# Optimization experiments

Hardware: AMD Instinct MI355X
Metric: run time of the kernel (lower is better)

Reference implementation:

```python
import jax, jax.numpy as jnp
from jax import lax
import numpy as np

D_MODEL = 2048
BATCH = 2
SEQ = 4096
DEPTH = 2
DEC_BATCH = 8
DEC_SEQ = 4096

D_FF = 5632
NORM_EPS = 1e-6

ATT_GROUPS = ((128, 1), (512, 4), (2048, 16))
N_ATT_GROUPS = 3
ATT_HEADS = 4
ATT_HEAD_DIM = 128
ATT_OUT_WIDTH = ATT_HEADS * ATT_HEAD_DIM
ATT_QKV_WIDTH = N_ATT_GROUPS * ATT_OUT_WIDTH

RET_HEADS = 4
RET_DK = 128
RET_DV = 256
RET_CHUNK = 128
RET_QK_WIDTH = RET_HEADS * RET_DK
RET_V_WIDTH = RET_HEADS * RET_DV
RET_NORM_EPS = 1e-5

RWKV_HEADS = 8
RWKV_N = 64
RWKV_WIDTH = RWKV_HEADS * RWKV_N
RWKV_DECAY_RANK = 64
RWKV_A_RANK = 64
RWKV_GATE_RANK = 128
RWKV_CONV = 3
RWKV_CONV_CH = 3 * RWKV_WIDTH + 2 * RWKV_DECAY_RANK + 2 * RWKV_A_RANK + RWKV_GATE_RANK
RWKV_NORM_EPS = 64e-5

N_BRANCH = 3
IN_SPLITS = (ATT_QKV_WIDTH, ATT_QKV_WIDTH, ATT_QKV_WIDTH, RET_QK_WIDTH, RET_QK_WIDTH, RET_V_WIDTH, RET_V_WIDTH, RWKV_CONV_CH, N_BRANCH * D_MODEL)
D_IN = 15744


def _offsets(sizes):
    out, acc = [], 0
    for n in sizes[:-1]:
        acc += n
        out.append(acc)
    return out


def _rms_norm(x, gain):
    x32 = x.astype(jnp.float32)
    y = x32 * lax.rsqrt(jnp.mean(x32 * x32, axis=-1, keepdims=True) + NORM_EPS)
    return (y * gain.astype(jnp.float32)).astype(x.dtype)


def _head_norm(y, gain, eps):
    mu = jnp.mean(y, axis=-1, keepdims=True)
    var = jnp.mean(jnp.square(y - mu), axis=-1, keepdims=True)
    return (y - mu) * lax.rsqrt(var + eps) * gain.astype(jnp.float32)


def _swiglu(x, w_gate, w_up, w_down):
    return (jax.nn.silu(x @ w_gate) * (x @ w_up)) @ w_down


def _alibi_slopes():
    n = N_ATT_GROUPS * ATT_HEADS
    return jnp.asarray(np.power(np.float32(2.0), -8.0 * np.arange(1, n + 1, dtype=np.float32) / n), jnp.float32)


def _dilated_group_attention(q, k, v, window, dilation, slopes):
    b, s, h, dh = q.shape
    half = window // (2 * dilation)
    blk = half
    sub_len = s // dilation
    nb = -(-sub_len // blk)
    lp = nb * blk

    def to_phase(t):
        t = t.reshape(b, sub_len, dilation, h, dh).transpose(0, 2, 1, 3, 4)
        t = jnp.pad(t, ((0, 0), (0, 0), (0, lp - sub_len), (0, 0), (0, 0)))
        return t.reshape(b, dilation, nb, blk, h, dh)

    def band(t):
        tp = jnp.pad(t, ((0, 0), (0, 0), (1, 1), (0, 0), (0, 0), (0, 0)))
        return jnp.concatenate([tp[:, :, :-2], tp[:, :, 1:-1], tp[:, :, 2:]], axis=3)

    qb = to_phase(q)
    kband = band(to_phase(k))
    vband = band(to_phase(v))
    scores = jnp.einsum('bpnqhd,bpnkhd->bpnhqk', qb, kband, preferred_element_type=jnp.float32) * (dh ** -0.5)
    qi = jnp.arange(blk)[:, None]
    kj = jnp.arange(3 * blk)[None, :]
    rel = kj - blk - qi
    key_idx = jnp.arange(nb)[:, None, None] * blk + (kj - blk)[None]
    valid = (jnp.abs(rel)[None] <= half) & (key_idx >= 0) & (key_idx < sub_len)
    dist = (dilation * jnp.abs(rel)).astype(jnp.float32)
    bias = -slopes[:, None, None] * dist[None]
    scores = jnp.where(valid[None, None, :, None], scores + bias[None, None, None], -jnp.inf)
    lse = jax.nn.logsumexp(scores, axis=-1)
    probs = jnp.exp(scores - lse[..., None])
    out = jnp.einsum('bpnhqk,bpnkhd->bpnqhd', probs.astype(v.dtype), vband, preferred_element_type=jnp.float32)

    def from_phase(t):
        t = t.reshape((b, dilation, lp) + t.shape[4:])[:, :, :sub_len]
        t = jnp.swapaxes(t, 1, 2)
        return t.reshape((b, s) + t.shape[3:])

    return from_phase(out), from_phase(jnp.swapaxes(lse, 3, 4))


def _dilated_attention(q, k, v):
    slopes = _alibi_slopes()
    outs, lses = [], []
    for g, (window, dilation) in enumerate(ATT_GROUPS):
        o, l = _dilated_group_attention(q[:, :, g], k[:, :, g], v[:, :, g], window, dilation, slopes[g * ATT_HEADS:(g + 1) * ATT_HEADS])
        outs.append(o)
        lses.append(l)
    weights = jax.nn.softmax(jnp.stack(lses, axis=0), axis=0)
    return jnp.einsum('gbsh,gbshd->bshd', weights, jnp.stack(outs, axis=0))


def _retention(q, k, v, decay_logit):
    b, s, h, dk = q.shape
    dv = v.shape[-1]
    c = RET_CHUNK
    nc = s // c
    f32 = jnp.float32

    def both(t):
        t = t.astype(f32)
        return jnp.stack([t, t[:, ::-1]], axis=0).reshape(2, b, nc, c, h, t.shape[-1])

    qd, kd, vd = both(q), both(k * (dk ** -0.5)), both(v)
    log_g = jax.nn.log_sigmoid(decay_logit.astype(f32))
    pos = jnp.arange(c, dtype=f32)
    diff = pos[:, None] - pos[None, :]
    dmat = jnp.where(diff >= 0, jnp.exp(jnp.maximum(diff, 0.0)[None, None] * log_g[:, :, None, None]), 0.0)
    scores = jnp.einsum('zbnihd,zbnjhd->zbnhij', qd, kd) * dmat[:, None, None]
    inner = jnp.einsum('zbnhij,zbnjhe->zbnihe', scores, vd)
    zeta = jnp.exp((c - 1 - pos)[None, :, None] * log_g[:, None, :])
    xi = jnp.exp((pos + 1)[None, :, None] * log_g[:, None, :])
    chunk_kv = jnp.einsum('zbnjhd,zbnjhe,zjh->nzbhde', kd, vd, zeta)
    g_chunk = jnp.exp(c * log_g)[:, None, :, None, None]

    def step(state, kv):
        return g_chunk * state + kv, state

    _, prev = lax.scan(step, jnp.zeros((2, b, h, dk, dv), f32), chunk_kv)
    cross = jnp.einsum('zbnihd,nzbhde->zbnihe', qd, prev) * xi[:, None, None, :, :, None]
    ret = (inner + cross).reshape(2, b, s, h, dv)
    return ret[0] + ret[1][:, ::-1]


def _rwkv7(feats, p):
    b, s, _ = feats.shape
    f32 = jnp.float32
    dtype = feats.dtype
    feats = lax.conv_general_dilated(feats, p['rwkv_conv'][:, None, :].astype(dtype), window_strides=(1,), padding=((RWKV_CONV // 2, RWKV_CONV // 2),), dimension_numbers=('NWC', 'WIO', 'NWC'), feature_group_count=RWKV_CONV_CH)
    r, k, v, w_lo, a_lo, g_lo = jnp.split(feats, _offsets((RWKV_WIDTH, RWKV_WIDTH, RWKV_WIDTH, 2 * RWKV_DECAY_RANK, 2 * RWKV_A_RANK, RWKV_GATE_RANK)), axis=-1)
    w_lo = w_lo.reshape(b, s, 2, RWKV_DECAY_RANK).astype(f32)
    a_lo = a_lo.reshape(b, s, 2, RWKV_A_RANK).astype(f32)
    logw = -jax.nn.softplus(-(p['rwkv_w0'].astype(f32) + jnp.einsum('bszr,zrc->bszc', jnp.tanh(w_lo), p['rwkv_w2'].astype(f32)))) - 0.5
    decay = jnp.exp(-jnp.exp(logw))
    a = jax.nn.sigmoid(p['rwkv_a0'].astype(f32) + jnp.einsum('bszr,zrc->bszc', a_lo, p['rwkv_a2'].astype(f32)))
    g = jax.nn.sigmoid(g_lo.astype(f32)) @ p['rwkv_g2'].astype(f32)

    def heads(t):
        return t.reshape(t.shape[:-1] + (RWKV_HEADS, RWKV_N))

    k32 = k.astype(f32)
    kk = heads(k32 * p['rwkv_k_k'].astype(f32))
    kk = kk * lax.rsqrt(jnp.sum(kk * kk, axis=-1, keepdims=True) + 1e-12)
    k_dir = heads(k32[:, :, None, :] * (1.0 + (a - 1.0) * p['rwkv_k_a'].astype(f32)))
    r_h = heads(r.astype(f32))
    v_h = heads(v.astype(f32))

    def per_dir(t):
        t = jnp.transpose(t, (1, 2, 0, 3, 4))
        return jnp.stack([t[:, 0], t[::-1, 1]], axis=1)

    def shared(t):
        t = jnp.swapaxes(t, 0, 1)
        return jnp.stack([t, t[::-1]], axis=1)

    xs = (per_dir(heads(decay)), per_dir(k_dir), shared(v_h), shared(r_h), shared(kk), per_dir(heads(a)))

    def step(state, inp):
        w_t, k_t, v_t, r_t, kk_t, a_t = inp
        sa = jnp.einsum('zbhvk,zbhk->zbhv', state, -kk_t)
        state = state * w_t[..., None, :] + sa[..., :, None] * (kk_t * a_t)[..., None, :] + v_t[..., :, None] * k_t[..., None, :]
        return state, jnp.einsum('zbhvk,zbhk->zbhv', state, r_t)

    _, ys = lax.scan(step, jnp.zeros((2, b, RWKV_HEADS, RWKV_N, RWKV_N), f32), xs)
    y = jnp.swapaxes(ys[:, 0] + ys[::-1, 1], 0, 1)
    y = _head_norm(y, heads(p['rwkv_ln_w']), RWKV_NORM_EPS) + heads(p['rwkv_ln_b'].astype(f32))
    bonus = jnp.sum(r_h[:, :, None] * k_dir * p['rwkv_r_k'].astype(f32), axis=-1, keepdims=True)
    y = y + jnp.sum(bonus, axis=2) * v_h
    return (y.reshape(b, s, RWKV_WIDTH) * g).astype(dtype)


def _encoder_layer(x, p):
    b, s, _ = x.shape
    f32 = jnp.float32
    x = x + 0.5 * _swiglu(_rms_norm(x, p['ffn1_norm']), p['ffn1_w_gate'], p['ffn1_w_up'], p['ffn1_w_down'])
    u = _rms_norm(x, p['mix_norm'])
    proj = u @ p['w_in']
    aq, ak, av, rq, rk, rv, rg, cfeat, gate_logits = jnp.split(proj, _offsets(IN_SPLITS), axis=-1)
    att_shape = (b, s, N_ATT_GROUPS, ATT_HEADS, ATT_HEAD_DIM)
    y_a = _dilated_attention(aq.reshape(att_shape), ak.reshape(att_shape), av.reshape(att_shape))
    y_a = y_a.reshape(b, s, ATT_OUT_WIDTH).astype(x.dtype)
    ret = _retention(rq.reshape(b, s, RET_HEADS, RET_DK), rk.reshape(b, s, RET_HEADS, RET_DK), rv.reshape(b, s, RET_HEADS, RET_DV), p['ret_decay_logit'])
    y_b = (jax.nn.silu(rg.astype(f32)) * _head_norm(ret, p['ret_norm'], RET_NORM_EPS).reshape(b, s, RET_V_WIDTH)).astype(x.dtype)
    y_c = _rwkv7(cfeat, p)
    gates = jax.nn.sigmoid(gate_logits.reshape(b, s, N_BRANCH, D_MODEL))
    merged = (gates[:, :, 0] * (y_a @ p['w_branch_a']) + gates[:, :, 1] * (y_b @ p['w_branch_b']) + gates[:, :, 2] * (y_c @ p['w_branch_c']))
    x = x + merged @ p['w_out']
    x = x + 0.5 * _swiglu(_rms_norm(x, p['ffn2_norm']), p['ffn2_w_gate'], p['ffn2_w_up'], p['ffn2_w_down'])
    return x


def setup_inputs(seed: int = 0) -> dict:
    key = jax.random.key(seed)
    ks = iter(jax.random.split(key, 40))
    f32 = jnp.float32

    def nrm(shape, scale):
        return scale * jax.random.normal(next(ks), shape, f32)

    def gain(shape):
        return 1.0 + 0.02 * jax.random.normal(next(ks), shape, f32)

    ret_base = jnp.log(jnp.power(2.0, 5.0 + jnp.arange(RET_HEADS, dtype=f32)) - 1.0)
    conv_base = jnp.array([0.25, 0.5, 0.25], f32)[None, :, None]
# ... rest of the reference not shown
```

## Files before the change

### kernel.hip

```cpp
#include <hip/hip_runtime.h>
#include <cstdio>
#include <cstdint>

#ifndef MK_PER_PHASE_LAUNCH
#define MK_PER_PHASE_LAUNCH 0
#endif
#ifndef MK_REP_SCAN
#define MK_REP_SCAN 1
#endif
#ifndef MK_REP_ATT
#define MK_REP_ATT 1
#endif
#ifndef MK_REP_RET
#define MK_REP_RET 1
#endif
#ifndef MK_REP_EW
#define MK_REP_EW 1
#endif
#ifndef MK_REP_UP
#define MK_REP_UP 1
#endif
#ifndef MK_PROBE_RESID
#define MK_PROBE_RESID 0
#endif
// ... 217 lines not shown
            PG8_LDA(At, 0, 1); PG8_STAGE(PG8_SB(0, 0), b2, vb2, qb2); PG8_STAGE(PG8_SB(0, 1), b2 + hb2, vb2, qb2); PG8_STAGE(PG8_SA(0, 0), a2, va2, qa2); \
            WV; PG8_WAIT_L(0); PG8_BAR; PG8_MMA(1, 0, At, B0); PG8_MMA(1, 1, At, B1); PG8_BAR; PG8_SCHED; \
              \
            PG8_LDB(B0, 1, 0); PG8_LDB(B1, 1, 1); PG8_SCHED; PG8_LDA(At, 1, 0); PG8_STAGE(PG8_SA(0, 1), a2 + ha2, va2, qa2); \
            PG8_WAIT_V(8); PG8_WAIT_L(0); PG8_BAR; PG8_MMA(0, 0, At, B0); PG8_MMA(0, 1, At, B1); PG8_BAR; PG8_SCHED; \
              \
            PG8_LDA(At, 1, 1); PG8_STAGE(PG8_SB(1, 0), b3, vb2, qb2); PG8_STAGE(PG8_SB(1, 1), b3 + hb2, vb2, qb2); PG8_STAGE(PG8_SA(1, 0), a3, va2, qa2); \
            PG8_WAIT_V(8); PG8_WAIT_L(0); PG8_BAR; PG8_MMA(1, 0, At, B0); PG8_MMA(1, 1, At, B1); PG8_BAR; PG8_SCHED; } while (0)
        { const int t = 0; PG8_KITER(PG8_WAIT_VP()); }
        for (int t = 2; t < nt; t += 2) PG8_KITER(PG8_WAIT_V(8));
#undef PG8_KITER
        if (wr == 0) PG8_BAR;
        { const int l2 = lane_id(); int fr2 = l2 & 15, fq2 = l2 >> 4; asm volatile("" : "+v"(fr2), "+v"(fq2)); E(acc, cur, wr, wc, fr2, fq2); }
        if (!has_next) break;
#pragma unroll
        for (int a = 0; a < 2; ++a)
#pragma unroll
            for (int b = 0; b < 2; ++b)
#pragma unroll
                for (int m = 0; m < 4; ++m)
#pragma unroll
                    for (int n = 0; n < 2; ++n) acc[a][b][m][n] = (f32x4){0.f, 0.f, 0.f, 0.f};
        cA = nA; cB = nB; vA = nvA; vB = nvB; qA = nqA; qB = nqB; ++ui;
        { int u2 = ui; asm volatile("" : "+s"(u2)); (void)S.next(u2, cur); }
        if (wr == 1) PG8_BAR;
    }
    PG8_WAIT_V(0);
    PG8_BAR;
#undef hA
#undef hB
#undef PG8_SA
#undef PG8_SB
#undef PG8_STAGE
#undef PG8_LDA
#undef PG8_LDB
#undef PG8_MMA
#undef PG8_WAIT_V
#undef PG8_WAIT_VP
#undef PG8_WAIT_L
#undef PG8_BAR
#undef PG8_SCHED
}
}
using pg8::UnitG;

constexpr size_t MiB = 1u << 20;
constexpr size_t WS_CTL = 0, CTL_ZERO_BYTES = 1 * MiB;
// ... 139 lines not shown
        }
    }
}
__device__ __forceinline__ void phase_final_norm(const Frame& F, const bf16* x, const float* gain, float* out) {
    for (int m = F.gw; m < T; m += F.NGW) {
        const v4u* xr = (const v4u*)(x + (size_t)m * D) + F.lane;
        v4u v[4]; float s = 0.f;
#pragma unroll
        for (int j = 0; j < 4; ++j) v[j] = xr[64 * j];
#pragma unroll
        for (int j = 0; j < 4; ++j)
#pragma unroll
            for (int q = 0; q < 4; ++q) { const float a = bf_lo(v[j][q]), b = bf_hi(v[j][q]); s += a * a + b * b; }
        const float rstd = 1.0f / sqrtf(wave_sum(s) * (1.0f / D) + 1e-6f);
        const f32x4* gr = (const f32x4*)gain + 2 * F.lane; f32x4* o = (f32x4*)(out + (size_t)m * D) + 2 * F.lane;
#pragma unroll
        for (int j = 0; j < 4; ++j) { const f32x4 g0 = gr[128 * j], g1 = gr[128 * j + 1]; const v4u w = v[j];
            f32x4 o0, o1; o0.x = bf_lo(w.x) * rstd * g0.x; o0.y = bf_hi(w.x) * rstd * g0.y; o0.z = bf_lo(w.y) * rstd * g0.z; o0.w = bf_hi(w.y) * rstd * g0.w;
            o1.x = bf_lo(w.z) * rstd * g1.x; o1.y = bf_hi(w.z) * rstd * g1.y; o1.z = bf_lo(w.w) * rstd * g1.z; o1.w = bf_hi(w.w) * rstd * g1.w;
            o[128 * j] = o0; o[128 * j + 1] = o1; }
    }
}

struct SchedPlain {
    const char* A; const char* B; int lda, ldb, K, nM, nN, G, c, wgm;
    __device__ __forceinline__ bool next(int i, UnitG& u) const {
        const int L = i * G + c; if (L >= nM * nN) return false;
        int pm, pn; pg8::tile_map(L, nM, nN, pm, pn, wgm);
        u.A = A + (size_t)pm * 256 * lda * 2; u.B = B + (size_t)pn * 256 * ldb * 2; u.lda = lda; u.ldb = ldb; u.K = K; u.O = nullptr; u.ldo = 0; u.kind = 0; u.x0 = pm; u.x1 = pn; return true;
    }
};
struct EpiSwiglu {
    static constexpr bool PERM = true; static constexpr int NST = 8;
    bf16* H;
    __device__ __forceinline__ void operator()(const f32x4 (&acc)[2][2][4][2], const UnitG& u, int wr, int wc, int fr, int fq) const {
        const int row0 = u.x0 * 256 + wr * 64 + fr, col0 = u.x1 * 128 + wc * 32 + 8 * fq;
#pragma unroll
        for (int ai = 0; ai < 2; ++ai)
#pragma unroll
            for (int m = 0; m < 4; ++m) {
                float h[8];
#pragma unroll
                for (int n = 0; n < 2; ++n)
#pragma unroll
                    for (int e = 0; e < 4; ++e) { const float g = acc[ai][0][m][n][e], up = acc[ai][1][m][n][e]; h[4 * n + e] = g * fsigmoid(g) * up; }
                v4u w; w.x = cvt_pk_bf16(h[0], h[1]); w.y = cvt_pk_bf16(h[2], h[3]); w.z = cvt_pk_bf16(h[4], h[5]); w.w = cvt_pk_bf16(h[6], h[7]);
// ... 10 lines not shown
#pragma unroll
        for (int ai = 0; ai < 2; ++ai)
#pragma unroll
            for (int m = 0; m < 4; ++m) { const bf16* rowp = R + (size_t)(row0 + ai * 128 + m * 16) * D + col0;
#pragma unroll
                for (int bj = 0; bj < 2; ++bj) xv[ai][m][bj] = *(const v4u*)(rowp + bj * 128); }
        asm volatile("" ::: "memory");
#pragma unroll
        for (int ai = 0; ai < 2; ++ai)
#pragma unroll
            for (int m = 0; m < 4; ++m) { bf16* rowp = X + (size_t)(row0 + ai * 128 + m * 16) * D + col0;
#pragma unroll
                for (int bj = 0; bj < 2; ++bj) { const f32x4 a0 = acc[ai][bj][m][0], a1 = acc[ai][bj][m][1]; const v4u r = xv[ai][m][bj]; v4u w;
                    w.x = cvt_pk_bf16(bf_lo(r.x) + a0.x * scale, bf_hi(r.x) + a0.y * scale); w.y = cvt_pk_bf16(bf_lo(r.y) + a0.z * scale, bf_hi(r.y) + a0.w * scale);
                    w.z = cvt_pk_bf16(bf_lo(r.z) + a1.x * scale, bf_hi(r.z) + a1.y * scale); w.w = cvt_pk_bf16(bf_lo(r.w) + a1.z * scale, bf_hi(r.w) + a1.w * scale);
                    *(v4u*)(rowp + bj * 128) = w; } }
        asm volatile("" ::: "memory");
    }
};
template <int KM>
struct EpiStore {
    static constexpr bool PERM = true; static constexpr int NST = 16;
    const float* b0; const float* b1; const float* dlog;
    __device__ __forceinline__ void operator()(const f32x4 (&acc)[2][2][4][2], const UnitG& u, int wr, int wc, int fr, int fq) const {
        const int row0 = wr * 64 + fr, col0 = wc * 32 + 8 * fq;
        bf16* O = (bf16*)u.O; const int kind = u.kind;
        float l2g[2] = {0.f, 0.f}, l2h[2] = {0.f, 0.f};
        if ((KM & 4) && kind == 2) {
#pragma unroll
            for (int ai = 0; ai < 2; ++ai) { const float lg = ((const GAS float*)dlog)[u.x0 + ai], lh = ((const GAS float*)dlog)[4 + u.x0 + ai];
                l2g[ai] = -__builtin_amdgcn_logf(1.0f + fexp(-lg)); l2h[ai] = -__builtin_amdgcn_logf(1.0f + fexp(-lh)); }
        }
#pragma unroll
        for (int ai = 0; ai < 2; ++ai)
#pragma unroll
            for (int m = 0; m < 4; ++m) { bf16* rowp = O + (size_t)(row0 + ai * 128 + m * 16) * u.ldo + col0;
#pragma unroll
                for (int bj = 0; bj < 2; ++bj) {
                    float v[8];
#pragma unroll
                    for (int n = 0; n < 2; ++n)
#pragma unroll
                        for (int e = 0; e < 4; ++e) v[4 * n + e] = acc[ai][bj][m][n][e];
                    v4u w;
                    if (!(KM & ~0x41) || kind == 0 || kind == 6) { }
                    else if ((KM & 0x82) && (kind == 1 || kind == 7)) {
#pragma unroll
                        for (int e = 0; e < 8; ++e) v[e] *= 0.08838834764831845f;
                    } else if ((KM & 4) && kind == 2) {
                        float v1[8];
#pragma unroll
                        for (int e = 0; e < 8; ++e) { const int pos = (col0 + e) & 127; const float b = v[e] * 0.08838834764831845f;
                            v1[e] = b * __builtin_amdgcn_exp2f(l2h[ai] * (float)pos); v[e] = b * __builtin_amdgcn_exp2f(l2g[ai] * (float)(127 - pos)); }
                        v4u w1; w1.x = cvt_pk_bf16(v1[0], v1[1]); w1.y = cvt_pk_bf16(v1[2], v1[3]); w1.z = cvt_pk_bf16(v1[4], v1[5]); w1.w = cvt_pk_bf16(v1[6], v1[7]);
                        *(v4u*)(rowp + (size_t)512 * T + bj * 128) = w1;
                    } else if ((KM & 16) && kind == 4) {
                        const int c = u.x1 * 256 + bj * 128 + col0;
#pragma unroll
                        for (int e = 0; e < 8; ++e) { const float xx = -(v[e] + b0[c + e]); const float sp = (xx > 15.f) ? xx : __builtin_amdgcn_logf(1.0f + fexp(xx)) * 0.69314718056f; v[e] = fexp(-sp - 0.5f); }
                    } else if ((KM & 32) && kind == 5) {
                        const int c = u.x1 * 256 + bj * 128 + col0 - 1024;
#pragma unroll
                        for (int e = 0; e < 8; ++e) v[e] = fsigmoid(v[e] + b1[c + e]);
                    }
                    if ((KM & 48) && (kind == 4 || kind == 5)) { w.x = pkh2(v[0], v[1]); w.y = pkh2(v[2], v[3]); w.z = pkh2(v[4], v[5]); w.w = pkh2(v[6], v[7]); }
                    else { w.x = cvt_pk_bf16(v[0], v[1]); w.y = cvt_pk_bf16(v[2], v[3]); w.z = cvt_pk_bf16(v[4], v[5]); w.w = cvt_pk_bf16(v[6], v[7]); }
                    bf16* dst = rowp + bj * 128;
                    if ((KM & 0x180) && (kind == 7 || kind == 8))
                        dst = O + ((size_t)(((u.x0 + 2 * wr + 4 * ai + (m >> 1)) * 4 + u.x1 + bj) * 8 + 2 * wc + (fq >> 1)) * 512 + (((fq & 1) * 32 + (m & 1) * 16 + fr) * 8));
                    else if ((KM & 0x200) && kind == 9)
                        dst = O + ((size_t)((((2 * u.x0 + ai) * 4 + 2 * wr + (m >> 1)) * (T / 32) + u.x1 + 4 * bj + wc) * 2 + (fq >> 1)) * 512 + (((fq & 1) * 32 + (m & 1) * 16 + fr) * 8));
                    *(v4u*)dst = w; } }
    }
};
struct SchedCF {
    SchedPlain P; char* O;
    __device__ __forceinline__ bool next(int i, UnitG& u) const { if (!P.next(i, u)) return false; u.O = O + ((size_t)u.x0 * 256 * 2048 + (size_t)u.x1 * 256) * 2; u.ldo = 2048; u.kind = 0; return true; }
};
struct SchedLR {
    SchedPlain P; char* EA; char* GT;
    __device__ __forceinline__ bool next(int i, UnitG& u) const {
        if (!P.next(i, u)) return false;
        if (u.x1 < 8) { u.O = EA + ((size_t)u.x0 * 256 * 2048 + (size_t)u.x1 * 256) * 2; u.ldo = 2048; u.kind = u.x1 < 4 ? 4 : 5; }
        else { u.O = GT + ((size_t)u.x0 * 256 * 512 + (size_t)(u.x1 - 8) * 256) * 2; u.ldo = 512; u.kind = 6; }
        { const int sl = u.x1 < 4 ? 0 : (u.x1 < 8 ? 1 : 2); u.A += sl * 256; u.B += sl * 256; u.K = 128; }
        return true;
    }
};
__device__ __forceinline__ int panel_tok0(int pn, int d) { const int n0 = pn * 256, seq = n0 >> 12, within = n0 & 4095, Lg = SEQ / d, p = within / Lg, s0 = within % Lg; return seq * SEQ + s0 * d + p; }
struct SchedAtt {
    const char* XN; const char* wt; char* ar; int G, c;
    __device__ __forceinline__ bool next(int i, UnitG& u) const {
        const int L = i * G + c; if (L >= 3840) return false;
        u.K = D; u.x0 = 0; u.x1 = 0;
        if (L < 2880) {
            const char* W = wt + WO_ATT;
            const int g = L / 960, rem = L % 960, d = (g == 0) ? 1 : (g == 1 ? 4 : 16);
            if (rem < 640) {
                int pm, pn; pg8::tile_map(rem, 160, 4, pm, pn);
                const int t0 = panel_tok0(pm, d);
                u.A = XN + (size_t)t0 * D * 2; u.lda = d * D;
                const int isk = pn >> 1, ct = pn & 1;
                u.B = W + (size_t)(isk * 1536 + g * 512 + ct * 256) * D * 2; u.ldb = D;
                u.O = ar + (isk ? AR_KA : AR_QA) + (size_t)g * T * 512 * 2; u.ldo = 512; u.kind = isk ? 8 : 7; u.x0 = 8 * pm; u.x1 = 2 * ct;
            } else {
                int pm, pn; pg8::tile_map(rem - 640, 2, 160, pm, pn);
                const int t0 = panel_tok0(pn, d);
                u.A = W + (size_t)(3072 + g * 512 + pm * 256) * D * 2; u.lda = D;
                u.B = XN + (size_t)t0 * D * 2; u.ldb = d * D;
                u.O = ar + AR_VTA + (size_t)g * 512 * T * 2; u.ldo = T; u.kind = 9; u.x0 = pm; u.x1 = 8 * pn;
            }
        } else if (L < 3520) {
            const char* W = wt + WO_RET;
            int pm, pn; pg8::tile_map(L - 2880, 160, 4, pm, pn);
            u.A = XN + (size_t)pm * 256 * D * 2; u.lda = D; u.ldb = D; u.ldo = 512;
            if (pn < 2) { u.B = W + (size_t)(pn * 256) * D * 2; u.O = ar + AR_RQ + ((size_t)pm * 256 * 512 + pn * 256) * 2; u.kind = 0; }
            else { u.B = W + (size_t)(512 + (pn - 2) * 256) * D * 2; u.O = ar + AR_RK + ((size_t)pm * 256 * 512 + (pn - 2) * 256) * 2; u.kind = 1; }
        } else {
            const char* W = wt + WO_RET;
            int pm, pn; pg8::tile_map(L - 3520, 2, 160, pm, pn);
            u.B = XN + (size_t)pn * 256 * D * 2; u.ldb = D; u.lda = D; u.ldo = T;
            u.A = W + (size_t)(512 + pm * 256) * D * 2; u.O = ar + AR_RKT + ((size_t)(pm * 256) * T + (size_t)pn * 256) * 2; u.kind = 2; u.x0 = 2 * pm;
        }
        return true;
    }
};
struct SchedRet {
    const char* XN; const char* W; char* ar; int G, c;
    __device__ __forceinline__ bool next(int i, UnitG& u) const {
        const int L = i * G + c; if (L >= 1280) return false;
        u.K = D; u.x0 = 0; u.x1 = 0; u.kind = 0; u.lda = D; u.ldb = D;
        if (L < 640) {
            int pm, pn; pg8::tile_map(L, 4, 160, pm, pn);
            u.A = W + (size_t)(1024 + pm * 256) * D * 2; u.B = XN + (size_t)pn * 256 * D * 2;
            u.O = ar + AR_RVT + ((size_t)pm * 256 * T + (size_t)pn * 256) * 2; u.ldo = T;
        } else {
            int pm, pn; pg8::tile_map(L - 640, 160, 4, pm, pn);
            u.A = XN + (size_t)pm * 256 * D * 2; u.B = W + (size_t)(2048 + pn * 256) * D * 2;
            u.O = ar + AR_RG + ((size_t)pm * 256 * 1024 + pn * 256) * 2; u.ldo = 1024;
        }
        return true;
    }
};
struct SchedMerge {
    const char* XN; const char* ar; const char* wt; int G, c;
    __device__ __forceinline__ bool next(int i, UnitG& u) const {
        const int L = (i / 6) * G + c, su = i % 6; if (L >= 1280) return false;
        int pm, pn; pg8::tile_map(L, 160, 8, pm, pn);
        u.x0 = pm; u.x1 = pn; u.kind = su; u.O = nullptr; u.ldo = 0;
        const int b = su >> 1;
        if (su & 1) { u.A = XN + (size_t)pm * 256 * D * 2; u.lda = D; u.K = D; u.B = wt + WO_GATE + (size_t)(b * 2048 + pn * 256) * D * 2; u.ldb = D; }
        else {
            const int kb = 512 << (b == 1 ? 1 : 0);
            const size_t yoff = (size_t)((b + 1) % 3) * (40 * MiB);
            const size_t woff = WO_BA + (size_t)(2 * b + 2 * (b >> 1)) * MiB;
            u.A = ar + yoff + (size_t)pm * 256 * kb * 2; u.lda = kb; u.K = kb;
            u.B = wt + woff + (size_t)pn * 256 * kb * 2; u.ldb = kb;
        }
// ... 22 lines not shown
        const GAS v4u* pp = (const GAS v4u*)scrP + tid; GAS v4u* pm_ = (GAS v4u*)scrM + tid;
#pragma unroll
        for (int ai = 0; ai < 2; ++ai)
#pragma unroll
            for (int bj = 0; bj < 2; ++bj)
#pragma unroll
                for (int m = 0; m < 4; ++m) {
                    const v4u pw = *pp; v4u mw = {0u, 0u, 0u, 0u}; if (su > 1) mw = *pm_;
                    const f32x4 g0 = acc[ai][bj][m][0], g1 = acc[ai][bj][m][1];
                    float v[8];
                    v[0] = fsigmoid(g0.x) * bf_lo(pw.x) + bf_lo(mw.x); v[1] = fsigmoid(g0.y) * bf_hi(pw.x) + bf_hi(mw.x);
                    v[2] = fsigmoid(g0.z) * bf_lo(pw.y) + bf_lo(mw.y); v[3] = fsigmoid(g0.w) * bf_hi(pw.y) + bf_hi(mw.y);
                    v[4] = fsigmoid(g1.x) * bf_lo(pw.z) + bf_lo(mw.z); v[5] = fsigmoid(g1.y) * bf_hi(pw.z) + bf_hi(mw.z);
                    v[6] = fsigmoid(g1.z) * bf_lo(pw.w) + bf_lo(mw.w); v[7] = fsigmoid(g1.w) * bf_hi(pw.w) + bf_hi(mw.w);
                    v4u w; w.x = cvt_pk_bf16(v[0], v[1]); w.y = cvt_pk_bf16(v[2], v[3]); w.z = cvt_pk_bf16(v[4], v[5]); w.w = cvt_pk_bf16(v[6], v[7]);
                    if (su < 5) *pm_ = w;
                    else *(v4u*)(MG + (size_t)(row0 + ai * 128 + m * 16) * D + col0 + bj * 128) = w;
                    pp += NTHR; pm_ += NTHR; asm volatile("" : "+v"(pp), "+v"(pm_) :: "memory");
                }
    }
};

#define MFMA32(a, b, c) __builtin_amdgcn_mfma_f32_32x32x16_bf16((a), (b), (c), 0, 0, 0)
__device__ __forceinline__ int rperm(int r) { return (r & 0x13) | ((r & 4) << 1) | ((r & 8) >> 1); }
__device__ __forceinline__ v4u pk8(const f32x16& o, int b) { v4u w; w.x = cvt_pk_bf16(o[b], o[b + 1]); w.y = cvt_pk_bf16(o[b + 2], o[b + 3]); w.z = cvt_pk_bf16(o[b + 4], o[b + 5]); w.w = cvt_pk_bf16(o[b + 6], o[b + 7]); return w; }
__device__ __forceinline__ void phase_rwkv_pre(const Frame& F, const Args& a, int l) {
    const bf16* CF = (const bf16*)(F.ws + WS_AR + AR_CF); unsigned short* RK = (unsigned short*)(F.ws + WS_AR + AR_RKVK); bf16* LR = (bf16*)(F.ws + WS_AR + AR_LR);
    const float* cw = a.in[F.z + 10] + (size_t)l * 3 * 1920; const float* kk_w = a.in[F.z + 16] + (size_t)l * 512;
    const int lane = F.lane;
    for (int t = F.gw; t < T; t += F.NGW) {
        const int s = t & 4095; const bool hp = s > 0, hn = s < 4095;
#pragma unroll
        for (int j = 0; j < 4; ++j) {
            if (j == 3 && lane >= 48) continue;
            const int cb = 512 * j + 8 * lane;
            const v4u zc = {0u, 0u, 0u, 0u};
            const v4u cur = *(const v4u*)(CF + (size_t)t * 2048 + cb);
            const v4u prv = hp ? *(const v4u*)(CF + (size_t)(t - 1) * 2048 + cb) : zc;
            const v4u nxt = hn ? *(const v4u*)(CF + (size_t)(t + 1) * 2048 + cb) : zc;
            float o[8];
#pragma unroll
            for (int q = 0; q < 4; ++q) {
                const unsigned wc_ = cur[q], wp = prv[q], wn = nxt[q];
                const int c = cb + 2 * q;
                o[2 * q] = cw[c] * bf_lo(wp) + cw[1920 + c] * bf_lo(wc_) + cw[3840 + c] * bf_lo(wn);
                o[2 * q + 1] = cw[c + 1] * bf_hi(wp) + cw[1920 + c + 1] * bf_hi(wc_) + cw[3840 + c + 1] * bf_hi(wn);
            }
// ... 574 lines not shown
        const float lg = dlog[z * 4 + h]; const float g = __builtin_amdgcn_exp2f(-__builtin_amdgcn_logf(1.0f + fexp(-lg)) * 128.0f);
        bf16* base = SB + (size_t)p * 32 * 65536 + (size_t)v * 8;
        float carry[8];
#pragma unroll
        for (int e = 0; e < 8; ++e) carry[e] = 0.f;
#pragma unroll 4
        for (int st = 0; st < 32; ++st) {
            const int n = z ? (31 - st) : st; v4u* ptr = (v4u*)(base + (size_t)n * 65536);
            const v4u kv = *ptr; v4u o;
#pragma unroll
            for (int q = 0; q < 4; ++q) { o[q] = pk2(carry[2 * q], carry[2 * q + 1]); carry[2 * q] = g * carry[2 * q] + bf_lo(kv[q]); carry[2 * q + 1] = g * carry[2 * q + 1] + bf_hi(kv[q]); }
            *ptr = o;
        }
    }
}
__device__ __forceinline__ void phase_ret_state(const Frame& F, const Args& a, int l) {
    const bf16* RKT = (const bf16*)(F.ws + WS_AR + AR_RKT); const bf16* RVT = (const bf16*)(F.ws + WS_AR + AR_RVT); bf16* SB = (bf16*)(F.ws + WS_AR + AR_SB);
    const float* dlog = a.in[F.z + 8] + (size_t)l * 8;
    const int lane = F.lane, li = lane & 31, hh = lane >> 5;
    if (F.wave >= 5) return;
    for (int q = F.bid * 5 + F.wave; q < 1280; q += F.G * 5) {
        const int kh = q & 1, dt = (q >> 1) & 7, z = (q >> 4) & 1, h = (q >> 5) & 3, seq = q >> 7;
        const float g = __builtin_amdgcn_exp2f(-__builtin_amdgcn_logf(1.0f + fexp(-dlog[z * 4 + h])) * 128.0f);
        const bf16* krow = RKT + (size_t)(z * 512 + h * 128 + 64 * kh + rperm(li)) * T + (size_t)seq * SEQ + 8 * hh;
        const bf16* vrow = RVT + (size_t)(h * 256 + 32 * dt + li) * T + (size_t)seq * SEQ + 8 * hh;
        bf16* srow = SB + ((size_t)((seq * 4 + h) * 32) * 256 + 32 * dt + li) * 256 + z * 128 + 64 * kh + 8 * hh;
        f32x16 acc0, acc1;
#pragma unroll
        for (int e = 0; e < 16; ++e) { acc0[e] = 0.f; acc1[e] = 0.f; }
        bf16x8 vf[8], kfa[8], kfb[8];
        { const int n0 = z ? 31 : 0;
#pragma unroll
          for (int ks = 0; ks < 8; ++ks) { vf[ks] = *(const bf16x8*)(vrow + 128 * n0 + 16 * ks); kfa[ks] = *(const bf16x8*)(krow + 128 * n0 + 16 * ks); kfb[ks] = *(const bf16x8*)(krow + (size_t)32 * T + 128 * n0 + 16 * ks); } }
#pragma unroll 1
        for (int st = 0; st < 32; ++st) {
            const int n = z ? (31 - st) : st; const int st1 = st < 31 ? st + 1 : 31, nn = z ? (31 - st1) : st1;
            bf16* sp = srow + (size_t)n * 65536;
            *(v4u*)sp = pk8(acc0, 0); *(v4u*)(sp + 16) = pk8(acc0, 8); *(v4u*)(sp + 32) = pk8(acc1, 0); *(v4u*)(sp + 48) = pk8(acc1, 8);
#pragma unroll
            for (int e = 0; e < 16; ++e) { acc0[e] *= g; acc1[e] *= g; }
#pragma unroll
            for (int ks = 0; ks < 8; ++ks) acc0 = MFMA32(kfa[ks], vf[ks], acc0);
#pragma unroll
            for (int ks = 0; ks < 8; ++ks) kfa[ks] = *(const bf16x8*)(krow + 128 * nn + 16 * ks);
#pragma unroll
            for (int ks = 0; ks < 8; ++ks) acc1 = MFMA32(kfb[ks], vf[ks], acc1);
#pragma unroll
            for (int ks = 0; ks < 8; ++ks) { kfb[ks] = *(const bf16x8*)(krow + (size_t)32 * T + 128 * nn + 16 * ks); vf[ks] = *(const bf16x8*)(vrow + 128 * nn + 16 * ks); }
        }
    }
}
__device__ __forceinline__ void phase_ret_out(const Frame& F, const Args& a, int l) {
    const bf16* RQ = (const bf16*)(F.ws + WS_AR + AR_RQ); const bf16* RKm = (const bf16*)(F.ws + WS_AR + AR_RK); const bf16* RVT = (const bf16*)(F.ws + WS_AR + AR_RVT);
    const bf16* RG = (const bf16*)(F.ws + WS_AR + AR_RG); const bf16* SB = (const bf16*)(F.ws + WS_AR + AR_SB); bf16* YB = (bf16*)(F.ws + WS_AR + AR_YB);
    const float* dlog = a.in[F.z + 8] + (size_t)l * 8; const float* rn = a.in[F.z + 9] + (size_t)l * 1024;
    constexpr int PLD = 272;
    LAS unsigned char* Pl = F.lds + RING_OFF;
    LAS f32x2* SX = (LAS f32x2*)(F.lds + RING_OFF + 4 * 32 * PLD);
    const int lane = F.lane, li = lane & 31, hh = lane >> 5, w = F.wave, qi = w & 3, dj = w >> 2;
    LAS unsigned char* stg = F.lds + RING_OFF + 40960 + w * (32 * PLD);
    for (int it = F.bid; it < 1280; it += F.G) {
        const int n = it & 31, h = (it >> 5) & 3, seq = it >> 7; const size_t tok0 = (size_t)seq * SEQ + 128 * n;
        const float l2g0 = -__builtin_amdgcn_logf(1.0f + fexp(-dlog[h])), l2g1 = -__builtin_amdgcn_logf(1.0f + fexp(-dlog[4 + h]));
        __syncthreads();
        const bf16* qrow = RQ + (tok0 + 32 * qi + li) * 512 + h * 128 + 8 * hh;
        bf16x8 qf[8];
#pragma unroll
        for (int ks = 0; ks < 8; ++ks) qf[ks] = *(const bf16x8*)(qrow + 16 * ks);
        const int ip = 32 * qi + li;
#pragma unroll 1
        for (int k2 = 0; k2 < 2; ++k2) {
            const int kt = 2 * dj + k2;
            const bf16* krow_ = RKm + (tok0 + 32 * kt + li) * 512 + h * 128 + 8 * hh;
            f32x16 x;
#pragma unroll
            for (int e = 0; e < 16; ++e) x[e] = 0.f;
#pragma unroll
            for (int ks = 0; ks < 8; ++ks) { const bf16x8 kf = *(const bf16x8*)(krow_ + 16 * ks); x = MFMA32(kf, qf[ks], x); }
#pragma unroll
            for (int q4 = 0; q4 < 4; ++q4) {
                float pv[4];
#pragma unroll
                for (int e = 0; e < 4; ++e) { const int jp = 32 * kt + e + 8 * q4 + 4 * hh; const int df = ip - jp;
                    const float f0 = (df >= 0) ? __builtin_amdgcn_exp2f(l2g0 * (float)df) : 0.f, f1 = (df <= 0) ? __builtin_amdgcn_exp2f(l2g1 * (float)(-df)) : 0.f;
                    pv[e] = x[4 * q4 + e] * (f0 + f1); }
                v2u pw; pw.x = cvt_pk_bf16(pv[0], pv[1]); pw.y = cvt_pk_bf16(pv[2], pv[3]);
                *(LAS v2u*)(Pl + (qi * 32 + li) * PLD + (kt * 32 + 8 * q4 + 4 * hh) * 2) = pw;
            }
        }
        LDS_WAIT(); __syncthreads();
        const float e0 = l2g0 * (float)(ip + 1), e1 = l2g1 * (float)(128 - ip);
        const float ratio = __builtin_amdgcn_exp2f(e0 - e1), xi1 = __builtin_amdgcn_exp2f(e1);
        f32x16 o[4]; float s1 = 0.f, s2 = 0.f;
#pragma unroll
        for (int dt = 0; dt < 4; ++dt) {
            const int dvr = 128 * dj + 32 * dt + li;
            const bf16* srow = SB + ((size_t)((seq * 4 + h) * 32 + n) * 256 + dvr) * 256 + 8 * hh;
            const bf16* vrow = RVT + (size_t)(h * 256 + dvr) * T + tok0 + 8 * hh;
            f32x16 acc;
#pragma unroll
            for (int e = 0; e < 16; ++e) acc[e] = 0.f;
            bf16x8 s0f[8], s1f[8], vff[8];
#pragma unroll
            for (int ks = 0; ks < 8; ++ks) { s0f[ks] = *(const bf16x8*)(srow + 16 * ks); s1f[ks] = *(const bf16x8*)(srow + 128 + 16 * ks); vff[ks] = *(const bf16x8*)(vrow + 16 * ks); }
            asm volatile("" ::: "memory");
#pragma unroll
            for (int ks = 0; ks < 8; ++ks) acc = MFMA32(s0f[ks], qf[ks], acc);
#pragma unroll
            for (int e = 0; e < 16; ++e) acc[e] *= ratio;
#pragma unroll
            for (int ks = 0; ks < 8; ++ks) acc = MFMA32(s1f[ks], qf[ks], acc);
#pragma unroll
            for (int e = 0; e < 16; ++e) acc[e] *= xi1;
#pragma unroll
            for (int ks = 0; ks < 8; ++ks) { const bf16x8 pf = *(const LAS bf16x8*)(Pl + (qi * 32 + li) * PLD + (16 * ks + 8 * hh) * 2); acc = MFMA32(vff[ks], pf, acc); }
#pragma unroll
            for (int e = 0; e < 16; ++e) { s1 += acc[e]; s2 += acc[e] * acc[e]; }
            o[dt] = acc;
        }
        s1 += shfl_xor_(s1, 32); s2 += shfl_xor_(s2, 32);
        if (hh == 0) SX[(dj * 4 + qi) * 32 + li] = (f32x2){s1, s2};
        LDS_WAIT(); __syncthreads();
        { const f32x2 ot = SX[((dj ^ 1) * 4 + qi) * 32 + li]; s1 += ot.x; s2 += ot.y; }
        const float mu = s1 * (1.0f / 256.0f); const float var = fmaxf(s2 * (1.0f / 256.0f) - mu * mu, 0.f); const float rstd = 1.0f / sqrtf(var + 1e-5f);
#pragma unroll
        for (int dt = 0; dt < 4; ++dt)
#pragma unroll
// ... 111 lines not shown
                        if (l + 1 < DEPTH) phase_wconv(F2, args, l + 1, wt, wt, 1); } }
                PH_END;
#elif MK_CHUNKED
#pragma nounroll
                for (int seg = 0; seg < RW_NSEG; ++seg) {
                    if (PH_ON) { PH_FRAME; phase_rwkv_prep(F, args, l, seg); }
                    PH_END;
                    if (PH_ON) { PH_FRAME; phase_rwkv_cscan(F, seg); }
                    PH_END;
                }
#else
                if (PH_ON) { PH_FRAME; phase_rwkv_scan(F, args, l); }
                PH_END;
#endif
                if (PH_ON) { PH_FRAME; phase_rwkv_post(F, args, l); }
                PH_END;
#else
                if (PH_ON) { PH_FRAME; phase_zero(F, ar + AR_YC, (size_t)T * 512 * 2); }
                PH_END;
#endif
#if (MK_MIXER & 2)
                PH_REP(2) { if (PH_ON) { PH_FRAME;
                    SchedAtt S{(const char*)XN, (const char*)WTH, (char*)ar, F.G, c};
                    EpiStore<0x387> E{nullptr, nullptr, args.in[z_ + 8] + (size_t)l * 8};
                    pg8::gemm_phase<EpiStore<0x387>, SchedAtt>(ring, S, E, F.tid);
                } PH_REPBAR(2); }
                PH_END;
                if (PH_ON) { PH_FRAME; phase_attn(F, args); }
                PH_END;
#if !(MK_MIXER & 4)
                if (PH_ON) { PH_FRAME; phase_attn_post(F, args); }
                PH_END;
#endif
#else
                if (PH_ON) { PH_FRAME; phase_zero(F, ar + AR_YA, (size_t)T * 512 * 2); }
                PH_END;
#endif
#if (MK_MIXER & 4)
                PH_REP(3) { if (PH_ON) { PH_FRAME;
#if (MK_MIXER & 2)
                    if (rep_ == 0) phase_attn_post(F, args);
                    __syncthreads();
#endif
                    SchedRet S{(const char*)XN, (const char*)(WTH + WO_RET), (char*)ar, F.G, c};
                    EpiStore<1> E{nullptr, nullptr, nullptr};
                    pg8::gemm_phase<EpiStore<1>, SchedRet>(ring, S, E, F.tid);
                } PH_REPBAR(3); }
                PH_END;
                if (PH_ON) { PH_FRAME; phase_ret_state(F, args, l); }
                PH_END;
                if (PH_ON) { PH_FRAME; phase_ret_out(F, args, l); }
                PH_END;
#else
                if (PH_ON) { PH_FRAME; phase_zero(F, ar + AR_YB, (size_t)T * 1024 * 2); }
                PH_END;
#endif
                PH_REP(4) { if (PH_ON) { PH_FRAME;
                    SchedMerge S{(const char*)XN, (const char*)ar, (const char*)WTH, F.G, c};
                    v4u* scr = (v4u*)(ar + AR_SCR) + (size_t)F.bid * 2 * 16 * NTHR;
                    EpiMerge E{scr, scr + 16 * NTHR, (bf16*)(ar + AR_MG)};
                    pg8::gemm_phase<EpiMerge, SchedMerge>(ring, S, E, F.tid);
                } PH_REPBAR(4); }
                PH_END;
                if (PH_ON) { PH_FRAME;
                    SchedPlain S{(const char*)(ar + AR_MG), (const char*)(WTH + WO_OUT), D, D, D, 160, 8, F.G, c, 8};
                    { EpiResid E{X, X, 1.0f};
                    pg8::gemm_phase<EpiResid, SchedPlain>(ring, S, E, F.tid); }
                }
                PH_END;
// ... 44 lines not shown
```

Baseline: 17.42 ms.

## Store retention Q/K/KT/VT/state in MFMA-fragment tiled layout

Retention projection epilogues now write RQ, RK, RKT, RVT and the chunk state buffer in a 512-element tile layout matching MFMA fragment order. The state and output phases then load each fragment as one contiguous lane*8 vector instead of strided row reads. The epilogue is also specialised per kind through a template dispatch, so each call runs only the branch it needs. This targets uncoalesced strided global loads in the retention phases. The cost is more complex index math in the epilogue and tight coupling between producer and consumer layouts.

```diff
diff --git a/kernel.hip b/kernel.hip
--- a/kernel.hip
+++ b/kernel.hip
@@ -263,7 +263,7 @@
 #pragma unroll
                     for (int n = 0; n < 2; ++n) acc[a][b][m][n] = (f32x4){0.f, 0.f, 0.f, 0.f};
         cA = nA; cB = nB; vA = nvA; vB = nvB; qA = nqA; qB = nqB; ++ui;
-        { int u2 = ui; asm volatile("" : "+s"(u2)); (void)S.next(u2, cur); }
+        { int u2 = __builtin_amdgcn_readfirstlane(ui); asm volatile("" : "+s"(u2)); (void)S.next(u2, cur); }
         if (wr == 1) PG8_BAR;
     }
     PG8_WAIT_V(0);
@@ -449,6 +449,7 @@
     }
 }
 
+__device__ __forceinline__ int rperm(int r) { return (r & 0x13) | ((r & 4) << 1) | ((r & 8) >> 1); }
 struct SchedPlain {
     const char* A; const char* B; int lda, ldb, K, nM, nN, G, c, wgm;
     __device__ __forceinline__ bool next(int i, UnitG& u) const {
@@ -505,11 +506,13 @@
 struct EpiStore {
     static constexpr bool PERM = true; static constexpr int NST = 16;
     const float* b0; const float* b1; const float* dlog;
-    __device__ __forceinline__ void operator()(const f32x4 (&acc)[2][2][4][2], const UnitG& u, int wr, int wc, int fr, int fq) const {
+    template <int KIND>
+    __device__ __forceinline__ void run(const f32x4 (&acc)[2][2][4][2], const UnitG& u, int wr, int wc, int fr, int fq) const {
         const int row0 = wr * 64 + fr, col0 = wc * 32 + 8 * fq;
-        bf16* O = (bf16*)u.O; const int kind = u.kind;
+        bf16* O = (bf16*)u.O;
+        const unsigned lof = (unsigned)((fq >> 1) * 512 + ((fq & 1) * 32 + (KIND == 2 ? rperm(fr) : fr)) * 8);
         float l2g[2] = {0.f, 0.f}, l2h[2] = {0.f, 0.f};
-        if ((KM & 4) && kind == 2) {
+        if (KIND == 2) {
 #pragma unroll
             for (int ai = 0; ai < 2; ++ai) { const float lg = ((const GAS float*)dlog)[u.x0 + ai], lh = ((const GAS float*)dlog)[4 + u.x0 + ai];
                 l2g[ai] = -__builtin_amdgcn_logf(1.0f + fexp(-lg)); l2h[ai] = -__builtin_amdgcn_logf(1.0f + fexp(-lh)); }
@@ -517,7 +520,7 @@
 #pragma unroll
         for (int ai = 0; ai < 2; ++ai)
 #pragma unroll
-            for (int m = 0; m < 4; ++m) { bf16* rowp = O + (size_t)(row0 + ai * 128 + m * 16) * u.ldo + col0;
+            for (int m = 0; m < 4; ++m)
 #pragma unroll
                 for (int bj = 0; bj < 2; ++bj) {
                     float v[8];
@@ -525,35 +528,46 @@
                     for (int n = 0; n < 2; ++n)
 #pragma unroll
                         for (int e = 0; e < 4; ++e) v[4 * n + e] = acc[ai][bj][m][n][e];
+                    bf16* dst;
+                    if (KIND == 7 || KIND == 8)
+                        dst = O + ((size_t)(((u.x0 + 2 * wr + 4 * ai + (m >> 1)) * 4 + u.x1 + bj) * 8 + 2 * wc) * 512 + (m & 1) * 128) + lof;
+                    else if (KIND == 9)
+                        dst = O + ((size_t)((((2 * u.x0 + ai) * 4 + 2 * wr + (m >> 1)) * (T / 32) + u.x1 + 4 * bj + wc) * 2) * 512 + (m & 1) * 128) + lof;
+                    else if (KIND == 2)
+                        dst = O + ((size_t)(((u.x0 + ai) * 4 + 2 * wr + (m >> 1)) * (T / 16) + u.x1 + 8 * bj + 2 * wc) * 512 + (m & 1) * 128) + lof;
+                    else if (KIND == 10)
+                        dst = O + ((size_t)((u.x0 * 8 + 2 * wr + 4 * ai + (m >> 1)) * (T / 16) + u.x1 + 8 * bj + 2 * wc) * 512 + (m & 1) * 128) + lof;
+                    else dst = O + (size_t)(row0 + ai * 128 + m * 16) * u.ldo + col0 + bj * 128;
                     v4u w;
-                    if (!(KM & ~0x41) || kind == 0 || kind == 6) { }
-                    else if ((KM & 0x82) && (kind == 1 || kind == 7)) {
+                    if (KIND == 1 || KIND == 7) {
 #pragma unroll
                         for (int e = 0; e < 8; ++e) v[e] *= 0.08838834764831845f;
-                    } else if ((KM & 4) && kind == 2) {
+                    } else if (KIND == 2) {
                         float v1[8];
 #pragma unroll
                         for (int e = 0; e < 8; ++e) { const int pos = (col0 + e) & 127; const float b = v[e] * 0.08838834764831845f;
                             v1[e] = b * __builtin_amdgcn_exp2f(l2h[ai] * (float)pos); v[e] = b * __builtin_amdgcn_exp2f(l2g[ai] * (float)(127 - pos)); }
                         v4u w1; w1.x = cvt_pk_bf16(v1[0], v1[1]); w1.y = cvt_pk_bf16(v1[2], v1[3]); w1.z = cvt_pk_bf16(v1[4], v1[5]); w1.w = cvt_pk_bf16(v1[6], v1[7]);
-                        *(v4u*)(rowp + (size_t)512 * T + bj * 128) = w1;
-                    } else if ((KM & 16) && kind == 4) {
+                        *(v4u*)(dst + (size_t)16 * (T / 16) * 512) = w1;
+                    } else if (KIND == 4) {
                         const int c = u.x1 * 256 + bj * 128 + col0;
 #pragma unroll
                         for (int e = 0; e < 8; ++e) { const float xx = -(v[e] + b0[c + e]); const float sp = (xx > 15.f) ? xx : __builtin_amdgcn_logf(1.0f + fexp(xx)) * 0.69314718056f; v[e] = fexp(-sp - 0.5f); }
-                    } else if ((KM & 32) && kind == 5) {
+                    } else if (KIND == 5) {
                         const int c = u.x1 * 256 + bj * 128 + col0 - 1024;
 #pragma unroll
                         for (int e = 0; e < 8; ++e) v[e] = fsigmoid(v[e] + b1[c + e]);
                     }
-                    if ((KM & 48) && (kind == 4 || kind == 5)) { w.x = pkh2(v[0], v[1]); w.y = pkh2(v[2], v[3]); w.z = pkh2(v[4], v[5]); w.w = pkh2(v[6], v[7]); }
+                    if (KIND == 4 || KIND == 5) { w.x = pkh2(v[0], v[1]); w.y = pkh2(v[2], v[3]); w.z = pkh2(v[4], v[5]); w.w = pkh2(v[6], v[7]); }
                     else { w.x = cvt_pk_bf16(v[0], v[1]); w.y = cvt_pk_bf16(v[2], v[3]); w.z = cvt_pk_bf16(v[4], v[5]); w.w = cvt_pk_bf16(v[6], v[7]); }
-                    bf16* dst = rowp + bj * 128;
-                    if ((KM & 0x180) && (kind == 7 || kind == 8))
-                        dst = O + ((size_t)(((u.x0 + 2 * wr + 4 * ai + (m >> 1)) * 4 + u.x1 + bj) * 8 + 2 * wc + (fq >> 1)) * 512 + (((fq & 1) * 32 + (m & 1) * 16 + fr) * 8));
-                    else if ((KM & 0x200) && kind == 9)
-                        dst = O + ((size_t)((((2 * u.x0 + ai) * 4 + 2 * wr + (m >> 1)) * (T / 32) + u.x1 + 4 * bj + wc) * 2 + (fq >> 1)) * 512 + (((fq & 1) * 32 + (m & 1) * 16 + fr) * 8));
-                    *(v4u*)dst = w; } }
+                    *(v4u*)dst = w; }
+    }
+    __device__ __forceinline__ void operator()(const f32x4 (&acc)[2][2][4][2], const UnitG& u, int wr, int wc, int fr, int fq) const {
+        const int kind = u.kind;
+#define ES_CASE(K) if (((KM >> (K)) & 1) && (kind == (K) || (KM & ~(1 << (K))) == 0)) { run<K>(acc, u, wr, wc, fr, fq); return; }
+        ES_CASE(0) ES_CASE(1) ES_CASE(2) ES_CASE(4) ES_CASE(5) ES_CASE(7) ES_CASE(8) ES_CASE(9) ES_CASE(10)
+        if ((KM >> 6) & 1) run<0>(acc, u, wr, wc, fr, fq);
+#undef ES_CASE
     }
 };
 struct SchedCF {
@@ -597,13 +611,14 @@
             const char* W = wt + WO_RET;
             int pm, pn; pg8::tile_map(L - 2880, 160, 4, pm, pn);
             u.A = XN + (size_t)pm * 256 * D * 2; u.lda = D; u.ldb = D; u.ldo = 512;
-            if (pn < 2) { u.B = W + (size_t)(pn * 256) * D * 2; u.O = ar + AR_RQ + ((size_t)pm * 256 * 512 + pn * 256) * 2; u.kind = 0; }
-            else { u.B = W + (size_t)(512 + (pn - 2) * 256) * D * 2; u.O = ar + AR_RK + ((size_t)pm * 256 * 512 + (pn - 2) * 256) * 2; u.kind = 1; }
+            u.x0 = 8 * pm;
+            if (pn < 2) { u.B = W + (size_t)(pn * 256) * D * 2; u.O = ar + AR_RQ; u.kind = 8; u.x1 = 2 * pn; }
+            else { u.B = W + (size_t)(512 + (pn - 2) * 256) * D * 2; u.O = ar + AR_RK; u.kind = 7; u.x1 = 2 * (pn - 2); }
         } else {
             const char* W = wt + WO_RET;
             int pm, pn; pg8::tile_map(L - 3520, 2, 160, pm, pn);
             u.B = XN + (size_t)pn * 256 * D * 2; u.ldb = D; u.lda = D; u.ldo = T;
-            u.A = W + (size_t)(512 + pm * 256) * D * 2; u.O = ar + AR_RKT + ((size_t)(pm * 256) * T + (size_t)pn * 256) * 2; u.kind = 2; u.x0 = 2 * pm;
+            u.A = W + (size_t)(512 + pm * 256) * D * 2; u.O = ar + AR_RKT; u.kind = 2; u.x0 = 2 * pm; u.x1 = 16 * pn;
         }
         return true;
     }
@@ -616,7 +631,7 @@
         if (L < 640) {
             int pm, pn; pg8::tile_map(L, 4, 160, pm, pn);
             u.A = W + (size_t)(1024 + pm * 256) * D * 2; u.B = XN + (size_t)pn * 256 * D * 2;
-            u.O = ar + AR_RVT + ((size_t)pm * 256 * T + (size_t)pn * 256) * 2; u.ldo = T;
+            u.O = ar + AR_RVT; u.ldo = T; u.kind = 10; u.x0 = pm; u.x1 = 16 * pn;
         } else {
             int pm, pn; pg8::tile_map(L - 640, 160, 4, pm, pn);
             u.A = XN + (size_t)pm * 256 * D * 2; u.B = W + (size_t)(2048 + pn * 256) * D * 2;
@@ -685,7 +700,6 @@
 };
 
 #define MFMA32(a, b, c) __builtin_amdgcn_mfma_f32_32x32x16_bf16((a), (b), (c), 0, 0, 0)
-__device__ __forceinline__ int rperm(int r) { return (r & 0x13) | ((r & 4) << 1) | ((r & 8) >> 1); }
 __device__ __forceinline__ v4u pk8(const f32x16& o, int b) { v4u w; w.x = cvt_pk_bf16(o[b], o[b + 1]); w.y = cvt_pk_bf16(o[b + 2], o[b + 3]); w.z = cvt_pk_bf16(o[b + 4], o[b + 5]); w.w = cvt_pk_bf16(o[b + 6], o[b + 7]); return w; }
 __device__ __forceinline__ void phase_rwkv_pre(const Frame& F, const Args& a, int l) {
     const bf16* CF = (const bf16*)(F.ws + WS_AR + AR_CF); unsigned short* RK = (unsigned short*)(F.ws + WS_AR + AR_RKVK); bf16* LR = (bf16*)(F.ws + WS_AR + AR_LR);
@@ -1306,31 +1320,31 @@
     for (int q = F.bid * 5 + F.wave; q < 1280; q += F.G * 5) {
         const int kh = q & 1, dt = (q >> 1) & 7, z = (q >> 4) & 1, h = (q >> 5) & 3, seq = q >> 7;
         const float g = __builtin_amdgcn_exp2f(-__builtin_amdgcn_logf(1.0f + fexp(-dlog[z * 4 + h])) * 128.0f);
-        const bf16* krow = RKT + (size_t)(z * 512 + h * 128 + 64 * kh + rperm(li)) * T + (size_t)seq * SEQ + 8 * hh;
-        const bf16* vrow = RVT + (size_t)(h * 256 + 32 * dt + li) * T + (size_t)seq * SEQ + 8 * hh;
-        bf16* srow = SB + ((size_t)((seq * 4 + h) * 32) * 256 + 32 * dt + li) * 256 + z * 128 + 64 * kh + 8 * hh;
+        const bf16* krow = RKT + ((size_t)((z * 4 + h) * 4 + 2 * kh) * (T / 16) + seq * (SEQ / 16)) * 512 + lane * 8;
+        const bf16* vrow = RVT + ((size_t)(h * 8 + dt) * (T / 16) + seq * (SEQ / 16)) * 512 + lane * 8;
+        bf16* srow = SB + ((((size_t)((seq * 4 + h) * 32) * 8 + dt) * 2 + z) * 8 + 4 * kh) * 512 + lane * 8;
         f32x16 acc0, acc1;
 #pragma unroll
         for (int e = 0; e < 16; ++e) { acc0[e] = 0.f; acc1[e] = 0.f; }
         bf16x8 vf[8], kfa[8], kfb[8];
         { const int n0 = z ? 31 : 0;
 #pragma unroll
-          for (int ks = 0; ks < 8; ++ks) { vf[ks] = *(const bf16x8*)(vrow + 128 * n0 + 16 * ks); kfa[ks] = *(const bf16x8*)(krow + 128 * n0 + 16 * ks); kfb[ks] = *(const bf16x8*)(krow + (size_t)32 * T + 128 * n0 + 16 * ks); } }
+          for (int ks = 0; ks < 8; ++ks) { vf[ks] = *(const bf16x8*)(vrow + 4096 * n0 + 512 * ks); kfa[ks] = *(const bf16x8*)(krow + 4096 * n0 + 512 * ks); kfb[ks] = *(const bf16x8*)(krow + (size_t)(T / 16) * 512 + 4096 * n0 + 512 * ks); } }
 #pragma unroll 1
         for (int st = 0; st < 32; ++st) {
             const int n = z ? (31 - st) : st; const int st1 = st < 31 ? st + 1 : 31, nn = z ? (31 - st1) : st1;
             bf16* sp = srow + (size_t)n * 65536;
-            *(v4u*)sp = pk8(acc0, 0); *(v4u*)(sp + 16) = pk8(acc0, 8); *(v4u*)(sp + 32) = pk8(acc1, 0); *(v4u*)(sp + 48) = pk8(acc1, 8);
+            *(v4u*)sp = pk8(acc0, 0); *(v4u*)(sp + 512) = pk8(acc0, 8); *(v4u*)(sp + 1024) = pk8(acc1, 0); *(v4u*)(sp + 1536) = pk8(acc1, 8);
 #pragma unroll
             for (int e = 0; e < 16; ++e) { acc0[e] *= g; acc1[e] *= g; }
 #pragma unroll
             for (int ks = 0; ks < 8; ++ks) acc0 = MFMA32(kfa[ks], vf[ks], acc0);
 #pragma unroll
-            for (int ks = 0; ks < 8; ++ks) kfa[ks] = *(const bf16x8*)(krow + 128 * nn + 16 * ks);
+            for (int ks = 0; ks < 8; ++ks) kfa[ks] = *(const bf16x8*)(krow + 4096 * nn + 512 * ks);
 #pragma unroll
             for (int ks = 0; ks < 8; ++ks) acc1 = MFMA32(kfb[ks], vf[ks], acc1);
 #pragma unroll
-            for (int ks = 0; ks < 8; ++ks) { kfb[ks] = *(const bf16x8*)(krow + (size_t)32 * T + 128 * nn + 16 * ks); vf[ks] = *(const bf16x8*)(vrow + 128 * nn + 16 * ks); }
+            for (int ks = 0; ks < 8; ++ks) { kfb[ks] = *(const bf16x8*)(krow + (size_t)(T / 16) * 512 + 4096 * nn + 512 * ks); vf[ks] = *(const bf16x8*)(vrow + 4096 * nn + 512 * ks); }
         }
     }
 }
@@ -1347,20 +1361,20 @@
         const int n = it & 31, h = (it >> 5) & 3, seq = it >> 7; const size_t tok0 = (size_t)seq * SEQ + 128 * n;
         const float l2g0 = -__builtin_amdgcn_logf(1.0f + fexp(-dlog[h])), l2g1 = -__builtin_amdgcn_logf(1.0f + fexp(-dlog[4 + h]));
         __syncthreads();
-        const bf16* qrow = RQ + (tok0 + 32 * qi + li) * 512 + h * 128 + 8 * hh;
+        const bf16* qrow = RQ + ((size_t)(((tok0 + 32 * qi) >> 5) * 4 + h) * 8) * 512 + lane * 8;
         bf16x8 qf[8];
 #pragma unroll
-        for (int ks = 0; ks < 8; ++ks) qf[ks] = *(const bf16x8*)(qrow + 16 * ks);
+        for (int ks = 0; ks < 8; ++ks) qf[ks] = *(const bf16x8*)(qrow + 512 * ks);
         const int ip = 32 * qi + li;
 #pragma unroll 1
         for (int k2 = 0; k2 < 2; ++k2) {
             const int kt = 2 * dj + k2;
-            const bf16* krow_ = RKm + (tok0 + 32 * kt + li) * 512 + h * 128 + 8 * hh;
+            const bf16* krow_ = RKm + ((size_t)(((tok0 + 32 * kt) >> 5) * 4 + h) * 8) * 512 + lane * 8;
             f32x16 x;
 #pragma unroll
             for (int e = 0; e < 16; ++e) x[e] = 0.f;
 #pragma unroll
-            for (int ks = 0; ks < 8; ++ks) { const bf16x8 kf = *(const bf16x8*)(krow_ + 16 * ks); x = MFMA32(kf, qf[ks], x); }
+            for (int ks = 0; ks < 8; ++ks) { const bf16x8 kf = *(const bf16x8*)(krow_ + 512 * ks); x = MFMA32(kf, qf[ks], x); }
 #pragma unroll
             for (int q4 = 0; q4 < 4; ++q4) {
                 float pv[4];
@@ -1379,14 +1393,14 @@
 #pragma unroll
         for (int dt = 0; dt < 4; ++dt) {
             const int dvr = 128 * dj + 32 * dt + li;
-            const bf16* srow = SB + ((size_t)((seq * 4 + h) * 32 + n) * 256 + dvr) * 256 + 8 * hh;
-            const bf16* vrow = RVT + (size_t)(h * 256 + dvr) * T + tok0 + 8 * hh;
+            const bf16* srow = SB + (((size_t)((seq * 4 + h) * 32 + n) * 8 + 4 * dj + dt) * 2) * 8 * 512 + lane * 8;
+            const bf16* vrow = RVT + ((size_t)(h * 8 + 4 * dj + dt) * (T / 16) + (tok0 >> 4)) * 512 + lane * 8;
             f32x16 acc;
 #pragma unroll
             for (int e = 0; e < 16; ++e) acc[e] = 0.f;
             bf16x8 s0f[8], s1f[8], vff[8];
 #pragma unroll
-            for (int ks = 0; ks < 8; ++ks) { s0f[ks] = *(const bf16x8*)(srow + 16 * ks); s1f[ks] = *(const bf16x8*)(srow + 128 + 16 * ks); vff[ks] = *(const bf16x8*)(vrow + 16 * ks); }
+            for (int ks = 0; ks < 8; ++ks) { s0f[ks] = *(const bf16x8*)(srow + 512 * ks); s1f[ks] = *(const bf16x8*)(srow + 4096 + 512 * ks); vff[ks] = *(const bf16x8*)(vrow + 512 * ks); }
             asm volatile("" ::: "memory");
 #pragma unroll
             for (int ks = 0; ks < 8; ++ks) acc = MFMA32(s0f[ks], qf[ks], acc);
@@ -1544,8 +1558,8 @@
 #if (MK_MIXER & 2)
                 PH_REP(2) { if (PH_ON) { PH_FRAME;
                     SchedAtt S{(const char*)XN, (const char*)WTH, (char*)ar, F.G, c};
-                    EpiStore<0x387> E{nullptr, nullptr, args.in[z_ + 8] + (size_t)l * 8};
-                    pg8::gemm_phase<EpiStore<0x387>, SchedAtt>(ring, S, E, F.tid);
+                    EpiStore<0x384> E{nullptr, nullptr, args.in[z_ + 8] + (size_t)l * 8};
+                    pg8::gemm_phase<EpiStore<0x384>, SchedAtt>(ring, S, E, F.tid);
                 } PH_REPBAR(2); }
                 PH_END;
                 if (PH_ON) { PH_FRAME; phase_attn(F, args); }
@@ -1565,8 +1579,8 @@
                     __syncthreads();
 #endif
                     SchedRet S{(const char*)XN, (const char*)(WTH + WO_RET), (char*)ar, F.G, c};
-                    EpiStore<1> E{nullptr, nullptr, nullptr};
-                    pg8::gemm_phase<EpiStore<1>, SchedRet>(ring, S, E, F.tid);
+                    EpiStore<0x401> E{nullptr, nullptr, nullptr};
+                    pg8::gemm_phase<EpiStore<0x401>, SchedRet>(ring, S, E, F.tid);
                 } PH_REPBAR(3); }
                 PH_END;
                 if (PH_ON) { PH_FRAME; phase_ret_state(F, args, l); }
```

After: 17.18 ms. Within noise of the previous version (-1.4%).
